# Performance work log

Measured on AMD Instinct MI355X. Metric: run time of the kernel, lower is better.

## Reference

```python
import math
import jax
import jax.numpy as jnp
from jax import lax

D_MODEL = 1024
BATCH = 8
SEQ = 2048
DEPTH = 2
DEC_BATCH = 128
DEC_SEQ = 4
PAST_LEN = 16384

MIX_WIDTH = D_MODEL
GROUP_WIDTH = MIX_WIDTH // 4
HEAD_DIM = 64
A_WIDTH = GROUP_WIDTH
A_HEADS = A_WIDTH // HEAD_DIM
A_CHUNK = 128
B_WIDTH = GROUP_WIDTH
B_HEADS = B_WIDTH // HEAD_DIM
B_DK = HEAD_DIM
B_DV = HEAD_DIM
B_CONV = 4
B_CHUNK = 64
C_WIDTH = GROUP_WIDTH
C_HEADS = C_WIDTH // HEAD_DIM
C_HD = HEAD_DIM
C_DECAY_LORA = 64
C_AAA_LORA = 64
C_GATE_LORA = 128
C_PROJ = 3 * C_WIDTH + C_DECAY_LORA + C_AAA_LORA + C_GATE_LORA
D_WIDTH = GROUP_WIDTH
POOL_WINDOWS = (2, 4, 8, 16)
D_GROUPS = len(POOL_WINDOWS)
D_GC = D_WIDTH // D_GROUPS
POOL_BUF = max(POOL_WINDOWS) - 1
D_FF = 4 * D_MODEL
NORM_EPS = 1e-6
L2_EPS = 1e-6
GN_EPS = 64e-5
A_COLS = 2 * A_WIDTH
B_COLS = 4 * B_WIDTH + 2 * B_HEADS
B_OFF = A_COLS
C_OFF = B_OFF + B_COLS
D_OFF = C_OFF + C_PROJ
IN_COLS = D_OFF + D_WIDTH


def rmsnorm(x, g):
    xf = x.astype(jnp.float32)
    y = xf * lax.rsqrt(jnp.mean(xf * xf, axis=-1, keepdims=True) + NORM_EPS)
    return (y * g.astype(jnp.float32)).astype(x.dtype)


def l2norm(x):
    xf = x.astype(jnp.float32)
    return xf * lax.rsqrt(jnp.sum(xf * xf, axis=-1, keepdims=True) + L2_EPS)


def chunk_gmlp(ap, ws, bs, vg):
    bn, L, _ = ap.shape
    u = jax.nn.gelu(ap[..., :A_WIDTH])
    v = rmsnorm(jax.nn.gelu(ap[..., A_WIDTH:]), vg)
    pad = (-L) % A_CHUNK
    vc = jnp.pad(v, ((0, 0), (0, pad), (0, 0))).reshape(bn, -1, A_CHUNK, A_HEADS, HEAD_DIM)
    causal = jnp.tril(jnp.ones((A_CHUNK, A_CHUNK), dtype=bool))
    wm = jnp.where(causal, ws, jnp.zeros_like(ws))
    mix = jnp.einsum('hts,bnshd->bnthd', wm, vc) + bs.T[None, None, :, :, None]
    mix = mix.reshape(bn, -1, A_WIDTH)[:, :L]
    return u * mix, v


def causal_dwconv(x, buf, w):
    K = w.shape[0]
    L = x.shape[1]
    xp = jnp.concatenate([buf.astype(x.dtype), x], axis=1)
    out = xp[:, 0:L] * w[0]
    for i in range(1, K):
        out = out + xp[:, i:i + L] * w[i]
    return out, xp[:, -(K - 1):]


def gated_delta_chunked(q, k, v, g, beta, S0):
    bn, L, H, dk = q.shape
    dv = v.shape[-1]
    C = B_CHUNK
    pad = (-L) % C
    if pad:
        pw = ((0, 0), (0, pad), (0, 0), (0, 0))
        q, k, v = jnp.pad(q, pw), jnp.pad(k, pw), jnp.pad(v, pw)
        g, beta = jnp.pad(g, pw[:3]), jnp.pad(beta, pw[:3])
    N = (L + pad) // C

    def blk(t):
        return jnp.moveaxis(t.reshape((bn, N, C) + t.shape[2:]), 3, 2)

    q, k, v, g, beta = blk(q), blk(k), blk(v), blk(g), blk(beta)
    G = jnp.cumsum(g, axis=-1)
    incl = jnp.tril(jnp.ones((C, C), dtype=bool))
    strict = jnp.tril(jnp.ones((C, C), dtype=bool), -1)
    decay = jnp.exp(jnp.where(incl, G[..., :, None] - G[..., None, :], -jnp.inf))
    kk = jnp.einsum('bnhid,bnhjd->bnhij', k, k)
    amat = jnp.eye(C, dtype=jnp.float32) + jnp.where(strict, beta[..., :, None] * kk * decay, 0.0)
    U = lax.linalg.triangular_solve(amat, beta[..., None] * v, left_side=True, lower=True,
                                    unit_diagonal=True)
    Wk = lax.linalg.triangular_solve(amat, (beta * jnp.exp(G))[..., None] * k, left_side=True,
                                     lower=True, unit_diagonal=True)
    QK = jnp.einsum('bnhid,bnhjd->bnhij', q, k) * decay
    Qg = q * jnp.exp(G)[..., None]
    Kt = k * jnp.exp(G[..., -1:] - G)[..., None]
    gl = jnp.exp(G[..., -1])

    def step(S, xs):
        u_n, wk_n, qk_n, qg_n, kt_n, gl_n = xs
        W = u_n - jnp.einsum('bhcd,bhde->bhce', wk_n, S)
        O = jnp.einsum('bhcd,bhde->bhce', qg_n, S) + jnp.einsum('bhij,bhje->bhie', qk_n, W)
        S = gl_n[..., None, None] * S + jnp.einsum('bhcd,bhce->bhde', kt_n, W)
        return S, O

    xs = tuple(jnp.moveaxis(t, 1, 0) for t in (U, Wk, QK, Qg, Kt, gl))
    S, O = lax.scan(step, S0, xs)
    O = jnp.transpose(O, (1, 0, 3, 2, 4)).reshape(bn, N * C, H, dv)[:, :L]
    return O, S


def gated_deltanet(bp, conv_buf, S0, conv_w, a_log, dt_bias, onorm_g):
    bn, L, _ = bp.shape
    qkv, new_buf = causal_dwconv(bp[..., :3 * B_WIDTH], conv_buf, conv_w)
    qkv = jax.nn.silu(qkv)
    gate = bp[..., 3 * B_WIDTH:4 * B_WIDTH].reshape(bn, L, B_HEADS, B_DV).astype(jnp.float32)
    beta_logit = bp[..., 4 * B_WIDTH:4 * B_WIDTH + B_HEADS].astype(jnp.float32)
    a_logit = bp[..., 4 * B_WIDTH + B_HEADS:].astype(jnp.float32)
    q = l2norm(qkv[..., :B_WIDTH].reshape(bn, L, B_HEADS, B_DK)) * (B_DK ** -0.5)
    k = l2norm(qkv[..., B_WIDTH:2 * B_WIDTH].reshape(bn, L, B_HEADS, B_DK))
    v = qkv[..., 2 * B_WIDTH:].reshape(bn, L, B_HEADS, B_DV).astype(jnp.float32)
    beta = jax.nn.sigmoid(beta_logit)
    g = -jnp.exp(a_log.astype(jnp.float32)) * jax.nn.softplus(a_logit + dt_bias.astype(jnp.float32))
    o, S = gated_delta_chunked(q, k, v, g, beta, S0.astype(jnp.float32))
    o = rmsnorm(o, onorm_g) * jax.nn.silu(gate)
    return o.reshape(bn, L, B_WIDTH).astype(bp.dtype), new_buf, S


def rwkv7_scan(r, w, k, v, kk, b, S0):
    def step(S, xs):
        r_t, w_t, k_t, v_t, kk_t, b_t = xs
        sk = jnp.einsum('bhk,bhkv->bhv', kk_t, S)
        S = (w_t[..., :, None] * S - b_t[..., :, None] * sk[..., None, :]
             + k_t[..., :, None] * v_t[..., None, :])
        return S, jnp.einsum('bhk,bhkv->bhv', r_t, S)

    xs = tuple(jnp.moveaxis(t, 1, 0) for t in (r, w, k, v, kk, b))
    S, ys = lax.scan(step, S0, xs)
    return jnp.moveaxis(ys, 0, 1), S


def rwkv7_mix(cp, shift_prev, S0, mu, w0, w2, a0, a2, g2, k_k, k_a, r_k, ln_g, ln_b):
    bn, L, _ = cp.shape
    prev = jnp.concatenate([shift_prev[:, None].astype(cp.dtype), cp[:, :-1]], axis=1)
    xm = (cp + (prev - cp) * mu).astype(jnp.float32)
    o1, o2, o3 = C_WIDTH, 2 * C_WIDTH, 3 * C_WIDTH
    o4, o5 = o3 + C_DECAY_LORA, o3 + C_DECAY_LORA + C_AAA_LORA
    r, k, v = xm[..., :o1], xm[..., o1:o2], xm[..., o2:o3]
    wl, al, gl = xm[..., o3:o4], xm[..., o4:o5], xm[..., o5:]
    w_log = -jax.nn.softplus(-(w0 + jnp.tanh(wl) @ w2)) - 0.5
    decay = jnp.exp(-jnp.exp(w_log))
    a = jax.nn.sigmoid(a0 + al @ a2)
    g = jax.nn.sigmoid(gl) @ g2

    def hs(t):
        return t.reshape(bn, L, C_HEADS, C_HD)

    kk = l2norm(hs(k * k_k))
    k = k * (1.0 + (a - 1.0) * k_a)
    r_h, k_h, v_h, a_h = hs(r), hs(k), hs(v), hs(a)
    y, S = rwkv7_scan(r_h, hs(decay), k_h, v_h, kk, kk * a_h, S0.astype(jnp.float32))
    mean = jnp.mean(y, axis=-1, keepdims=True)
    var = jnp.mean(jnp.square(y - mean), axis=-1, keepdims=True)
    y = ((y - mean) * lax.rsqrt(var + GN_EPS)).reshape(bn, L, C_WIDTH) * ln_g + ln_b
    y = y + (jnp.sum(r_h * k_h * r_k, axis=-1, keepdims=True) * v_h).reshape(bn, L, C_WIDTH)
    return (y * g).astype(cp.dtype), cp[:, -1], S


def multiscale_pool(dp, buf, start, d_w, d_scale):
    bn, L, _ = dp.shape
    xp = jnp.concatenate([buf.astype(dp.dtype), dp], axis=1)
    cs = jnp.pad(jnp.cumsum(xp.astype(jnp.float32), axis=1), ((0, 0), (1, 0), (0, 0)))
    pos = start + jnp.arange(L)
    end = cs[:, POOL_BUF + 1:POOL_BUF + 1 + L]
    means = []
    for gi, w in enumerate(POOL_WINDOWS):
        sl = slice(gi * D_GC, (gi + 1) * D_GC)
        s = end[..., sl] - cs[:, POOL_BUF + 1 - w:POOL_BUF + 1 - w + L, sl]
        cnt = jnp.minimum(pos + 1, w).astype(jnp.float32)[None, :, None]
        means.append(s / cnt)
    mean = jnp.stack(means, axis=2)
    diff = mean - dp.reshape(bn, L, D_GROUPS, D_GC).astype(jnp.float32)
    out = jnp.einsum('blgc,gcd->blgd', diff, d_w.astype(jnp.float32)).reshape(bn, L, D_WIDTH)
    return (out * d_scale).astype(dp.dtype), xp[:, -POOL_BUF:]


def run_trunk(x, start, b_conv, b_ssm, c_shift, c_wkv, d_pool, p):
    n_av, n_bc, n_bs, n_cs, n_cw, n_dp = [], [], [], [], [], []
    for l in range(DEPTH):
        h = rmsnorm(x, p['norm1_g'][l])
        proj = h @ p['w_in'][l]
        a_out, a_v = chunk_gmlp(proj[..., :B_OFF], p['a_ws'][l], p['a_bs'][l], p['a_vnorm_g'][l])
        b_out, nb_conv, nb_ssm = gated_deltanet(proj[..., B_OFF:C_OFF], b_conv[l], b_ssm[l],
                                                p['b_conv_w'][l], p['b_a_log'][l],
                                                p['b_dt_bias'][l], p['b_onorm_g'][l])
        c_out, nc_shift, nc_wkv = rwkv7_mix(proj[..., C_OFF:D_OFF], c_shift[l], c_wkv[l],
                                            p['c_mu'][l], p['c_w0'][l], p['c_w2'][l],
                                            p['c_a0'][l], p['c_a2'][l], p['c_g2'][l],
                                            p['c_k_k'][l], p['c_k_a'][l], p['c_r_k'][l],
                                            p['c_ln_g'][l], p['c_ln_b'][l])
        d_out, nd_pool = multiscale_pool(proj[..., D_OFF:], d_pool[l], start,
                                         p['d_w'][l], p['d_scale'][l])
        mixed = jnp.concatenate([a_out, b_out, c_out, d_out], axis=-1).astype(x.dtype)
        x = x + mixed @ p['w_out'][l]
        hm = rmsnorm(x, p['norm2_g'][l])
        x = x + jnp.square(jax.nn.relu(hm @ p['w_up'][l])) @ p['w_down'][l]
        n_av.append(a_v)
        n_bc.append(nb_conv)
        n_bs.append(nb_ssm)
        n_cs.append(nc_shift)
        n_cw.append(nc_wkv)
        n_dp.append(nd_pool)
    y = rmsnorm(x, p['final_g'])
    return (y, jnp.stack(n_av), jnp.stack(n_bc), jnp.stack(n_bs), jnp.stack(n_cs),
            jnp.stack(n_cw), jnp.stack(n_dp))


# ... rest of the reference not shown
```

## Files before the change

kernel.hip:

```cpp
#include <hip/hip_runtime.h>
#include <hip/hip_cooperative_groups.h>
#include <cstdio>
#include <cstdint>
namespace cg = cooperative_groups;
#define MK_PER_PHASE 0
namespace pg8 {
#define PG8_LAS __attribute__((address_space(3)))
typedef unsigned short bf16_t;
typedef short bf16x8 __attribute__((ext_vector_type(8)));
typedef float f32x4 __attribute__((ext_vector_type(4)));
typedef unsigned u32x4 __attribute__((ext_vector_type(4)));
constexpr int BM = 256, BK = 64, HALF = 128, HTB = HALF * BK * 2  , STAGE_BYTES = 8 * HTB, NXCD = 8, WGM = 8;

__host__ __device__ __forceinline__ int lds_byte(int r, int c) { const int st = (r >> 4) * 2 + (c >> 5), rr = r & 15, cc = c & 31, ob = rr * 64 + cc * 2; return st * 1024 + (ob ^ (((ob >> 9) & 1) << 5)); }
__host__ __device__ __forceinline__ void stage_rc(int b, int& R, int& C) { const int st = b / 1024, sb = b % 1024, swz = sb ^ (((sb >> 9) & 1) << 5); R = (st >> 1) * 16 + swz / 64; C = (st & 1) * 32 + (swz % 64) / 2; }
__host__ __device__ __forceinline__ int perm32(int rho) { const int n = rho >> 4, i = rho & 15; return 8 * (i >> 2) + 4 * n + (i & 3); }

struct Unit { int pm, pn, kofs, nt, part; };
struct Gemm { const bf16_t* A; const bf16_t* Bt; int M, N, K; };

struct StaticOrder {
    int nM, nN, nwg, G, c;
    __host__ __device__ void init(int M, int N, int G_, int c_) { nM = M / BM; nN = N / BM; nwg = nM * nN; G = G_; c = c_; }
    __host__ __device__ bool next(int i, Unit& u) const {
// ... 179 lines not shown
        unsigned nloc = b.st[0], nx = b.st[1];
        if (nloc == 0u) { xcd_barrier_complete(bar, b.x, nloc, nx); b.st[0] = nloc; b.st[1] = nx; }
        const unsigned old = xb_add(&bar[XB_XSUB(b.x)], 1u);
        const unsigned gen = old / nloc;
        if (old + 1u == (gen + 1u) * nloc) {
            __builtin_amdgcn_fence(__ATOMIC_RELEASE, "agent");
            asm volatile("s_waitcnt vmcnt(0)" ::: "memory");
            const unsigned og = xb_add(&bar[XB_TOP], 1u);
            const unsigned tg = og / nx;
            if (og + 1u == (tg + 1u) * nx) xb_add(&bar[XB_TOPGEN], 1u);
            else XB_SPIN(xb_ld(&bar[XB_TOPGEN]) == tg, bar);
            __builtin_amdgcn_fence(__ATOMIC_ACQUIRE, "agent");
            xb_add(&bar[XB_XGEN(b.x)], 1u);
            asm volatile("s_waitcnt vmcnt(0)" ::: "memory");
        } else {
            XB_SPIN(xb_ld(&bar[XB_XGEN(b.x)]) == gen, bar);
            __builtin_amdgcn_fence(__ATOMIC_ACQUIRE, "agent");
            asm volatile("s_waitcnt vmcnt(0)" ::: "memory");
        }
    }
    __syncthreads();
}

typedef unsigned short bf16;
typedef pg8::f32x4 f32x4;
typedef pg8::u32x4 u32x4;
constexpr int DM = 1024, T_P = 16384, T_S = 512, TT = 16896, PN = 3072, NIN = 2816, FF = 4096;
constexpr float NORM_EPS = 1e-6f;
constexpr int PC_A = 0, PC_BQ = 512, PC_BK = 768, PC_BV = 1024, PC_BG = 1280, PC_C = 1536, PC_D = 2560, PC_BA = 2816;
constexpr size_t MiB = 1u << 20;
constexpr size_t WS_ROWSS = 0;
constexpr size_t WS_RK = 512 * 1024;
constexpr size_t WS_BAR = 800 * 1024;
constexpr size_t WS_W = 1 * MiB;
constexpr size_t WS_XB = 49 * MiB;
constexpr size_t WS_P = 82 * MiB;
constexpr size_t WS_MIXED = 181 * MiB;
constexpr size_t WS_HID = 82 * MiB;
constexpr size_t WS_AUXW = 214 * MiB;
constexpr size_t WS_AUXA = WS_AUXW + (size_t)TT * 256 * 4;
constexpr size_t WS_AUXG = WS_AUXA + (size_t)TT * 256 * 2;
constexpr size_t WS_LW = WS_AUXG + (size_t)TT * 256 * 2;
constexpr size_t WS_BAW = WS_LW + 2 * 81920 * 2;
constexpr size_t WS_BA = WS_BAW + 2 * 16 * 1024 * 2;
constexpr size_t WS_END = WS_BA + (size_t)TT * 8 * 4;
static_assert(WS_END <= 256 * MiB, "ws map");
constexpr size_t WOFF_IN = 0, WOFF_OUT = 3145728, WOFF_UP = 4194304, WOFF_DOWN = 8388608, WL_ELEMS = 12582912;
constexpr size_t O_YP = 0, O_YS = O_YP + (size_t)T_P * DM, O_PBC = O_YS + (size_t)T_S * DM, O_PBS = O_PBC + 2 * 8 * 3 * 768, O_PCS = O_PBS + 2 * 8 * 4 * 4096,
                 O_PCW = O_PCS + 2 * 8 * 1024, O_PDP = O_PCW + 2 * 8 * 4 * 4096, O_SAV = O_PDP + 2 * 8 * 15 * 256, O_SBC = O_SAV + 2 * 128 * 4 * 256,
                 O_SBS = O_SBC + 2 * 128 * 3 * 768, O_SCS = O_SBS + 2 * 128 * 4 * 4096, O_SCW = O_SCS + 2 * 128 * 1024, O_SDP = O_SCW + 2 * 128 * 4 * 4096,
                 O_END = O_SDP + 2 * 128 * 15 * 256;
static_assert(O_END == 28426240, "d_out map");
constexpr int LDS_BYTES = 163840;
constexpr int NPHASE = 16;

struct Args { const float* in[34]; float* out; unsigned char* ws; int ph_lo, ph_hi; };
enum { I_XP = 0, I_XS, I_SBC, I_SBS, I_SCS, I_SCW, I_SDP, I_N1G, I_WIN, I_AWS, I_ABS, I_AVG, I_BCW, I_BAL, I_BDT, I_BON, I_CMU, I_CW0, I_CW2, I_CA0, I_CA2, I_CG2,
       I_CKK, I_CKA, I_CRK, I_CLG, I_CLB, I_DW, I_DSC, I_WOUT, I_N2G, I_WUP, I_WDN, I_FG };

#define LDS_WAIT() asm volatile("s_waitcnt lgkmcnt(0)" ::: "memory")

__device__ __forceinline__ int otid() { int t = threadIdx.x; asm volatile("" : "+v"(t)); return t; }
__device__ __forceinline__ float bf2f(unsigned h) { return __uint_as_float(h << 16); }
__device__ __forceinline__ unsigned f2bf(float f) { unsigned u = __float_as_uint(f); return (u + 0x7fffu + ((u >> 16) & 1u)) >> 16; }
__device__ __forceinline__ unsigned pk2(float lo, float hi) { return f2bf(lo) | (f2bf(hi) << 16); }
__device__ __forceinline__ void ld8(const bf16* p, float (&o)[8]) {
// ... 32 lines not shown
    x += __int_as_float(__builtin_amdgcn_update_dpp(0, __float_as_int(x), 0x4E, 0xF, 0xF, false));
    x += __int_as_float(__builtin_amdgcn_update_dpp(0, __float_as_int(x), 0x141, 0xF, 0xF, false));
    x += __int_as_float(__builtin_amdgcn_update_dpp(0, __float_as_int(x), 0x140, 0xF, 0xF, false));
    return x;
}

template <bool RELU2> struct EpiScale {
    static constexpr bool PERM = true, AFTER_DRAIN = false;
    bf16* O; int ldc; const float* rss;
    __device__ __forceinline__ void operator()(const f32x4 (&acc)[2][2][4][2], const pg8::Unit& u, int wr, int wc, int fr, int fq) const {
        const int row0 = u.pm * 256 + wr * 64 + fr, col0 = u.pn * 256 + wc * 32 + 8 * fq;
#pragma unroll
        for (int ai = 0; ai < 2; ++ai)
#pragma unroll
            for (int m = 0; m < 4; ++m) {
                const int r = row0 + ai * 128 + m * 16;
                const float rs = rsqrtf(rss[r] * (1.f / 1024.f) + NORM_EPS);
                bf16* rowp = O + (size_t)r * ldc + col0;
#pragma unroll
                for (int bj = 0; bj < 2; ++bj) {
                    f32x4 v0 = acc[ai][bj][m][0] * rs, v1 = acc[ai][bj][m][1] * rs;
                    if (RELU2) {
#pragma unroll
                        for (int e = 0; e < 4; ++e) { const float p0 = fmaxf(v0[e], 0.f), p1 = fmaxf(v1[e], 0.f); v0[e] = p0 * p0; v1[e] = p1 * p1; }
                    }
                    u32x4 w; w.x = pg8::cvt_pk_bf16(v0[0], v0[1]); w.y = pg8::cvt_pk_bf16(v0[2], v0[3]); w.z = pg8::cvt_pk_bf16(v1[0], v1[1]); w.w = pg8::cvt_pk_bf16(v1[2], v1[3]);
                    *(u32x4*)(rowp + bj * 128) = w;
                }
            }
    }
};
struct EpiRes {
    static constexpr bool PERM = true, AFTER_DRAIN = false;
    float* X; bf16* XB; float* rss; const float* Sp; const float* Ss;
    __device__ __forceinline__ void operator()(const f32x4 (&acc)[2][2][4][2], const pg8::Unit& u, int wr, int wc, int fr, int fq) const {
        const int row0 = u.pm * 256 + wr * 64 + fr, col0 = u.pn * 256 + wc * 32 + 8 * fq;
#pragma unroll
        for (int ai = 0; ai < 2; ++ai)
#pragma unroll
            for (int m = 0; m < 4; ++m) {
                const int r = row0 + ai * 128 + m * 16;
                const float* srow = Sp ? (r < T_P ? Sp + (size_t)r * 1024 : Ss + (size_t)(r - T_P) * 1024) : X + (size_t)r * 1024;
                float ss = 0.f;
#pragma unroll
                for (int bj = 0; bj < 2; ++bj) {
                    float* xp = X + (size_t)r * 1024 + col0 + bj * 128;
                    const float* sp = srow + col0 + bj * 128;
                    const f32x4 x0 = *(const f32x4*)sp + acc[ai][bj][m][0], x1 = *(const f32x4*)(sp + 4) + acc[ai][bj][m][1];
                    *(f32x4*)xp = x0; *(f32x4*)(xp + 4) = x1;
                    u32x4 w; w.x = pg8::cvt_pk_bf16(x0[0], x0[1]); w.y = pg8::cvt_pk_bf16(x0[2], x0[3]); w.z = pg8::cvt_pk_bf16(x1[0], x1[1]); w.w = pg8::cvt_pk_bf16(x1[2], x1[3]);
                    *(u32x4*)(XB + (size_t)r * 1024 + col0 + bj * 128) = w;
                    ss += (x0[0] * x0[0] + x0[1] * x0[1]) + (x0[2] * x0[2] + x0[3] * x0[3]) + (x1[0] * x1[0] + x1[1] * x1[1]) + (x1[2] * x1[2] + x1[3] * x1[3]);
                }
                ss += __shfl_xor(ss, 16); ss += __shfl_xor(ss, 32);
                if (fq == 0) atomicAdd(rss + r, ss);
            }
    }
};

struct DownOrder {
    int c, snt;
    __device__ __forceinline__ bool next(int i, pg8::Unit& u) const {
        if (i == 0) { const int v = (c & 7) * 32 + (c >> 3); u.pm = v >> 2; u.pn = v & 3; u.kofs = 0; u.nt = 0; u.part = -1; return true; }
        if (i == 1 && c < 64) { const int su = c >> 3, sl = c & 7; u.pm = 64 + (su >> 2); u.pn = su & 3; u.kofs = sl * snt * 64 * 2; u.nt = snt; u.part = sl; return true; }
        return false;
    }
    __device__ __forceinline__ void a_ready(const pg8::Unit&) const {}
    __device__ __forceinline__ void done(const pg8::Unit&) const {}
};
struct EpiResSplit {
    static constexpr bool PERM = true, AFTER_DRAIN = false;
    float* X; bf16* XB; float* rss; float* part; const float* Sp; const float* Ss;
    __device__ __forceinline__ void operator()(const f32x4 (&acc)[2][2][4][2], const pg8::Unit& u, int wr, int wc, int fr, int fq) const {
        if (u.part < 0) { EpiRes E{X, XB, rss, Sp, Ss}; E(acc, u, wr, wc, fr, fq); return; }
        const int row0 = (u.pm - 64) * 256 + wr * 64 + fr, col0 = u.pn * 256 + wc * 32 + 8 * fq;
        float* pp = part + (size_t)u.part * 512 * 1024;
#pragma unroll
        for (int ai = 0; ai < 2; ++ai)
#pragma unroll
            for (int m = 0; m < 4; ++m)
#pragma unroll
                for (int bj = 0; bj < 2; ++bj) {
                    float* xp = pp + (size_t)(row0 + ai * 128 + m * 16) * 1024 + col0 + bj * 128;
                    *(f32x4*)xp = acc[ai][bj][m][0]; *(f32x4*)(xp + 4) = acc[ai][bj][m][1];
                }
    }
};
__device__ __forceinline__ void sample_fix(const Args& a, float* rss, const float* part, const float* Ss = nullptr) {
    const int tid = otid(), lane = tid & 63, wave = tid >> 6;
    bf16* xb = (bf16*)(a.ws + WS_XB);
    for (int r = T_P + blockIdx.x * 8 + wave; r < TT; r += gridDim.x * 8) {
        float4* xi = (float4*)(a.out + (size_t)r * 1024);
        const float4* xs = Ss ? (const float4*)(Ss + (size_t)(r - T_P) * 1024) : (const float4*)xi;
        uint2* bo = (uint2*)(xb + (size_t)r * 1024);
        float ss = 0.f;
#pragma unroll
        for (int j = 0; j < 4; ++j) {
            float4 v = xs[lane + 64 * j];
#pragma unroll
            for (int s = 0; s < 8; ++s) { const float4 p = ((const float4*)(part + ((size_t)s * 512 + (r - T_P)) * 1024))[lane + 64 * j]; v.x += p.x; v.y += p.y; v.z += p.z; v.w += p.w; }
            xi[lane + 64 * j] = v;
            ss += (v.x * v.x + v.y * v.y) + (v.z * v.z + v.w * v.w); uint2 w; w.x = pk2(v.x, v.y); w.y = pk2(v.z, v.w); bo[lane + 64 * j] = w;
        }
        ss = wave_sum(ss);
        if (lane == 0) rss[r] = ss;
    }
}

template <class Epi> __device__ __forceinline__ void skinny_gemm(const bf16* __restrict__ A  , const bf16* __restrict__ Bt, int N, int K, const Epi& E) {
    const int tid = otid(), wave = tid >> 6, lane = tid & 63, fr = lane & 15, fq = lane >> 4;
    const int nN = N >> 7, nU = 8 * nN;
    for (int u = blockIdx.x; u < nU; u += gridDim.x) {
        const int mb = u / nN, nb = u - mb * nN, n0 = nb * 128 + wave * 16;
        const bf16* ap = A + (size_t)(mb * 64 + fr) * K + 8 * fq;
        const bf16* bp = Bt + (size_t)(n0 + fr) * K + 8 * fq;
        f32x4 acc[4];
#pragma unroll
        for (int m = 0; m < 4; ++m) acc[m] = (f32x4){0.f, 0.f, 0.f, 0.f};
#pragma unroll 4
        for (int k = 0; k < K; k += 32) {
            const pg8::bf16x8 bfr = *(const pg8::bf16x8*)(bp + k);
#pragma unroll
            for (int m = 0; m < 4; ++m) { const pg8::bf16x8 af = *(const pg8::bf16x8*)(ap + (size_t)m * 16 * K + k); acc[m] = __builtin_amdgcn_mfma_f32_16x16x32_bf16(bfr, af, acc[m], 0, 0, 0); }
        }
        E(acc, T_P + mb * 64 + fr, n0 + 4 * fq, fq);
    }
}
template <bool RELU2> struct SkScale {
    bf16* O; int ldc; const float* rss;
    __device__ __forceinline__ void operator()(const f32x4 (&acc)[4], int row, int col, int fq) const {
#pragma unroll
// ... 58 lines not shown
__device__ __forceinline__ void convert_layer(const Args& a, int l, float* scr, int gw, int NGW, int lane) {
    bf16* wb = (bf16*)(a.ws + WS_W) + (size_t)l * WL_ELEMS;
    for (int it = gw; it < 6016; it += NGW) {
        int r = it;
        if (r < 1408) tr_item(a.in[I_WIN] + (size_t)l * 1024 * 2824, 1024, 2824, wb + WOFF_IN, a.in[I_N1G] + l * 1024, true, scr, r, 88, lane);
        else if ((r -= 1408) < 512) tr_item(a.in[I_WOUT] + (size_t)l * 1024 * 1024, 1024, 1024, wb + WOFF_OUT, nullptr, false, scr, r, 32, lane);
        else if ((r -= 512) < 2048) tr_item(a.in[I_WUP] + (size_t)l * 1024 * 4096, 1024, 4096, wb + WOFF_UP, a.in[I_N2G] + l * 1024, false, scr, r, 128, lane);
        else { r -= 2048; tr_item(a.in[I_WDN] + (size_t)l * 4096 * 1024, 4096, 1024, wb + WOFF_DOWN, nullptr, false, scr, r, 32, lane); }
    }
}
__device__ __forceinline__ void phase0(const Args& a, unsigned char* lds) {
    const int tid = otid(), lane = tid & 63, wave = tid >> 6;
    const int gw = blockIdx.x * 8 + wave, NGW = gridDim.x * 8;
    float* scr = (float*)(lds + wave * 16384);
    convert_layer(a, 0, scr, gw, NGW, lane);
    if (MK_PER_PHASE || gridDim.x != 256) convert_layer(a, 1, scr, gw, NGW, lane);
    {
        bf16* BAW = (bf16*)(a.ws + WS_BAW);
        for (int i = blockIdx.x * 512 + tid; i < 2 * 16 * 1024; i += gridDim.x * 512) {
            const int l = i >> 14, n = (i >> 10) & 15, kk = i & 1023;
            const float v = n < 8 ? a.in[I_WIN][((size_t)l * 1024 + kk) * 2824 + 1536 + n] * a.in[I_N1G][l * 1024 + kk] : 0.f;
            BAW[i] = (bf16)f2bf(v);
        }
    }
    float* rowss = (float*)(a.ws + WS_ROWSS);
    bf16* xb = (bf16*)(a.ws + WS_XB);
    for (int r = gw; r < TT; r += NGW) {
        const float* src = r < T_P ? a.in[I_XP] + (size_t)r * 1024 : a.in[I_XS] + (size_t)(r - T_P) * 1024;
        float4 v[4]; float ss = 0.f;
#pragma unroll
        for (int j = 0; j < 4; ++j) { v[j] = ((const float4*)src)[lane + 64 * j]; ss += (v[j].x * v[j].x + v[j].y * v[j].y) + (v[j].z * v[j].z + v[j].w * v[j].w); }
        ss = wave_sum(ss);
        if (lane == 0) rowss[r] = ss;
        uint2* bo = (uint2*)(xb + (size_t)r * 1024);
#pragma unroll
        for (int j = 0; j < 4; ++j) { uint2 w; w.x = pk2(v[j].x, v[j].y); w.y = pk2(v[j].z, v[j].w); bo[lane + 64 * j] = w; }
    }
    for (int i = blockIdx.x * 512 + tid; i < 4 * TT; i += gridDim.x * 512) rowss[TT + i] = 0.f;
    {
        bf16* LW = (bf16*)(a.ws + WS_LW);
        for (int i = blockIdx.x * 512 + tid; i < 2 * 81920; i += gridDim.x * 512) {
            const int l = i / 81920; int r = i - l * 81920; float v;
            if (r < 16384) { const int c = r >> 6, j = r & 63; v = a.in[I_CW2][((size_t)l * 64 + j) * 256 + c]; }
            else if (r < 32768) { r -= 16384; const int c = r >> 6, j = r & 63; v = a.in[I_CA2][((size_t)l * 64 + j) * 256 + c]; }
            else if (r < 65536) { r -= 32768; const int c = r >> 7, j = r & 127; v = a.in[I_CG2][((size_t)l * 128 + j) * 256 + c]; }
            else { r -= 65536; const int c = r >> 6, cin = r & 63; v = a.in[I_DW][(((size_t)l * 4 + (c >> 6)) * 64 + cin) * 64 + (c & 63)]; }
            LW[i] = (bf16)f2bf(v);
        }
    }
}

template <int N> __device__ __forceinline__ void prev_c(const Args& a, int l, int row, int ccol, float (&o)[N]) {
    const bf16* P = (const bf16*)(a.ws + WS_P);
    bool first, smp = row >= T_P; int b = 0;
    if (!smp) first = (row & 2047) == 0; else { const int rs = row - T_P; first = (rs & 3) == 0; b = rs >> 2; }
    const int pr = row > 0 ? row - 1 : 0;
    float pv[N], sv[N];
    ldbf<N>(P + (size_t)pr * PN + PC_C + ccol, pv);
    ldf<N>(a.in[I_SCS] + ((size_t)l * 128 + b) * 1024 + ccol, sv);
#pragma unroll
    for (int i = 0; i < N; ++i) o[i] = first ? (smp ? sv[i] : 0.f) : pv[i];
}

__device__ __forceinline__ int tile_row(int tile, int i) { return i < 64 ? tile * 64 + i : T_P + tile * 2 + (i - 64); }
constexpr int XS = 264;
template <int KSTEPS> __device__ __forceinline__ void lora_mfma(const bf16* X, int joff, const bf16* __restrict__ WT, int wave, int lane, f32x4 (&acc)[5][2]) {
    const int fr = lane & 15, fq = lane >> 4;
#pragma unroll
    for (int m = 0; m < 5; ++m) { acc[m][0] = (f32x4){0.f, 0.f, 0.f, 0.f}; acc[m][1] = (f32x4){0.f, 0.f, 0.f, 0.f}; }
// ... 268 lines not shown
        }
    }
#pragma unroll
    for (int m = 0; m < 5; ++m) *(f32x4*)(red + ((wave * 80) + m * 16 + fr) * 16 + 4 * fq) = acc[m];
    __syncthreads();
    const float* rss = (const float*)(a.ws + WS_ROWSS) + (size_t)(2 * l) * TT;
    float* BA = (float*)(a.ws + WS_BA);
    for (int e = tid; e < 66 * 8; e += 512) {
        const int tok = e >> 3, n = e & 7, row = tile_row(tile, tok);
        float s = 0.f;
#pragma unroll
        for (int w = 0; w < 8; ++w) s += red[(w * 80 + tok) * 16 + n];
        BA[(size_t)row * 8 + n] = s * rsqrtf(rss[row] * (1.f / 1024.f) + NORM_EPS);
    }
    __syncthreads();
}

__device__ __forceinline__ void phase_pre(const Args& a, int l, unsigned char* lds, int mode = 0) {
    float* L = (float*)lds;
    const int G = gridDim.x, g = blockIdx.x;
    if (mode != 2) for (int tile = g; tile < 256; tile += G) { aux_tile(a, l, tile, lds); pool_tile(a, l, tile, lds); ba_tile(a, l, tile, lds); }
    if (mode != 1) for (int it = g; it < 512; it += G) gmlp_prompt_item(a, l, it, lds);
    for (int it = g; it < 128; it += G) gmlp_sample_item(a, l, it, L);
}

struct ChunkD { int valid, mixer, h, cg, b, sample, row0, t0, n, first, last; };
__device__ __forceinline__ ChunkD get_chunk(int idx, int g, int G, int mode = 0) {
    ChunkD d; d.valid = 0; d.mixer = 0; d.h = 0; d.cg = 0; d.b = 0; d.sample = 0; d.row0 = 0; d.t0 = 0; d.n = 0; d.first = 0; d.last = 0;
    int nP = g < 256 ? (256 - g + G - 1) / G : 0;
    int nS = g < 4096 ? (4096 - g + G - 1) / G : 0;
    nS = 0;
    if (mode == 2) nP = 0;
    if (idx < nP * 64) {
        const int gi = g + (idx >> 6) * G, ch = idx & 63;
        const int it = (G == 256) ? (gi & 7) * 32 + (gi >> 3) : gi;
        d.valid = 1; d.cg = it & 3; d.mixer = (it >> 2) & 1; d.h = (it >> 3) & 3; d.b = it >> 5; d.sample = 0; d.row0 = d.b * 2048; d.t0 = ch * 32; d.n = 32; d.first = ch == 0; d.last = ch == 63;
    } else {
        const int j = idx - nP * 64;
        if (j < nS) { const int it = g + j * G; d.valid = 1; d.mixer = it & 1; d.cg = (it >> 1) & 3; d.h = (it >> 3) & 3; d.b = it >> 5; d.sample = 1; d.row0 = T_P + d.b * 4; d.t0 = 0; d.n = 4; d.first = 1; d.last = 1; }
    }
    return d;
}
constexpr int OPB_FLOATS = 10752;

struct Raw { uint4 u[8]; unsigned s[4]; float w[2]; };
__device__ __forceinline__ void unpack8(const uint4 u, float (&o)[8]) {
    o[0] = __uint_as_float(u.x << 16); o[1] = __uint_as_float(u.x & 0xffff0000u); o[2] = __uint_as_float(u.y << 16); o[3] = __uint_as_float(u.y & 0xffff0000u);
    o[4] = __uint_as_float(u.z << 16); o[5] = __uint_as_float(u.z & 0xffff0000u); o[6] = __uint_as_float(u.w << 16); o[7] = __uint_as_float(u.w & 0xffff0000u);
}
__device__ __forceinline__ uint4 pack8f(const float* p) {
    const float4 x = *(const float4*)p, y = *(const float4*)(p + 4);
    uint4 o; o.x = pk2(x.x, x.y); o.y = pk2(x.z, x.w); o.z = pk2(y.x, y.y); o.w = pk2(y.z, y.w); return o;
}
__device__ __forceinline__ void raw_load(const Args& a, int l, const ChunkD& d, int ptid, Raw& R) {
    const int tok = ptid >> 3, sub = ptid & 7;
    if (!d.valid || tok >= d.n) return;
    const int t = d.t0 + tok, row = d.row0 + t;
    const bf16* P = (const bf16*)(a.ws + WS_P);
    const uint4 z4 = make_uint4(0u, 0u, 0u, 0u);
    if (d.mixer == 0) {
        const int cq = d.h * 64 + sub * 8, cv = 512 + d.h * 64 + d.cg * 16 + sub * 2;
#pragma unroll
        for (int k = 0; k < 4; ++k) {
            const int tt = t - 3 + k;
            if (tt >= 0) { const bf16* pr = P + (size_t)(d.row0 + tt) * PN + PC_BQ; R.u[k] = *(const uint4*)(pr + cq); R.u[4 + k] = *(const uint4*)(pr + 256 + cq); R.s[k] = *(const unsigned*)(pr + cv); }
            else if (d.sample) { const float* sp = a.in[I_SBC] + (((size_t)l * 128 + d.b) * 3 + (tt + 3)) * 768; R.u[k] = pack8f(sp + cq); R.u[4 + k] = pack8f(sp + 256 + cq); R.s[k] = pk2(sp[cv], sp[cv + 1]); }
            else { R.u[k] = z4; R.u[4 + k] = z4; R.s[k] = 0u; }
        }
        { const float* ba = (const float*)(a.ws + WS_BA) + (size_t)row * 8; R.w[0] = ba[d.h]; R.w[1] = ba[4 + d.h]; }
// ... 238 lines not shown
        for (int k = 0; k < 64; ++k) sp[k * 64] = S[k];
    }
}

__device__ __forceinline__ void phase_scan(const Args& a, int l, unsigned char* lds, int mode = 0) {
    const int tid = otid(), lane = tid & 63, wave = __builtin_amdgcn_readfirstlane(tid >> 6);
    const int G = gridDim.x, g = blockIdx.x;
    float* OB = (float*)lds;
    float* YB = OB + 2 * OPB_FLOATS + 512;
    float* CST = YB + 2 * 8192;
    const bool prod = wave >= 4; const int ptid = tid - 256;
    ChunkD cp = get_chunk(0, g, G, mode), c0 = cp, c1 = get_chunk(1, g, G, mode), c2 = get_chunk(2, g, G, mode);
    Raw RA, RB;
    f2 S01 = {0.f, 0.f}, S23 = {0.f, 0.f}; float Sn[4] = {0.f, 0.f, 0.f, 0.f};
    if (prod) { raw_load(a, l, c0, ptid, RA); prep_math(a, l, c0, RA, OB, CST, ptid); raw_load(a, l, c1, ptid, RA); }
    else if (c0.valid && c0.first && c0.sample) { const float* sp = state_in_ptr(a, l, c0, lane & 15, wave * 4 + (lane >> 4)); Sn[0] = sp[0]; Sn[1] = sp[64]; Sn[2] = sp[128]; Sn[3] = sp[192]; }
    __syncthreads();
    int idx = 0;
    while (c0.valid) {
        if (!prod) consume_chunk(a, l, c0, c1, OB + (idx & 1) * OPB_FLOATS, YB + (idx & 1) * 8192, S01, S23, Sn, wave, lane);
        else { raw_load(a, l, c2, ptid, RB); prep_math(a, l, c1, RA, OB + ((idx + 1) & 1) * OPB_FLOATS, CST, ptid); if (idx > 0) flush_y(a, cp, YB + ((idx - 1) & 1) * 8192, ptid); }
        __syncthreads();
        cp = c0; c0 = c1; c1 = c2; c2 = get_chunk(idx + 3, g, G, mode); ++idx;
        if (!c0.valid) break;
        if (!prod) consume_chunk(a, l, c0, c1, OB + (idx & 1) * OPB_FLOATS, YB + (idx & 1) * 8192, S01, S23, Sn, wave, lane);
        else { raw_load(a, l, c2, ptid, RA); prep_math(a, l, c1, RB, OB + ((idx + 1) & 1) * OPB_FLOATS, CST, ptid); flush_y(a, cp, YB + ((idx - 1) & 1) * 8192, ptid); }
        __syncthreads();
        cp = c0; c0 = c1; c1 = c2; c2 = get_chunk(idx + 3, g, G, mode); ++idx;
    }
    if (prod && idx > 0) flush_y(a, cp, YB + ((idx - 1) & 1) * 8192, ptid);
    __syncthreads();
    if (mode != 1) {
        float* wl = (float*)lds + wave * 320;
        if (G == 256) { const int v = (g & 7) * 32 + (g >> 3); if ((v >> 2) & 1) { const int rank = ((v >> 3) << 2) | (v & 3); for (int it = rank * 8 + wave; it < 1024; it += 128 * 8) sample_item(a, l, it, wl, lane); } }
        else for (int it = g * 8 + wave; it < 1024; it += G * 8) sample_item(a, l, it, wl, lane);
        __syncthreads();
    }
}

__device__ __forceinline__ void phase_post(const Args& a, int l) {
    const int tid = otid(), lane = tid & 63, wave = tid >> 6;
    const int gw = blockIdx.x * 8 + wave, NGW = gridDim.x * 8;
    const bf16* P = (const bf16*)(a.ws + WS_P);
    bf16* mixed = (bf16*)(a.ws + WS_MIXED);
    const float* yraw = (const float*)(a.ws + WS_XB);
    const int h = lane >> 4, col = lane * 4;
    for (int r = gw; r < TT; r += NGW) {
        const bf16* Prow = P + (size_t)r * PN;
        {
            const float4 o = *(const float4*)(yraw + (size_t)r * 256 + col);
            const float ss = sum16((o.x * o.x + o.y * o.y) + (o.z * o.z + o.w * o.w));
            const float rstd = rsqrtf(ss * (1.f / 64.f) + NORM_EPS);
            float gt[4]; ld4(Prow + PC_BG + col, gt);
            const float* on = a.in[I_BON] + l * 64 + (col & 63);
            uint2 w; w.x = pk2(o.x * rstd * on[0] * silu(gt[0]), o.y * rstd * on[1] * silu(gt[1])); w.y = pk2(o.z * rstd * on[2] * silu(gt[2]), o.w * rstd * on[3] * silu(gt[3]));
            *(uint2*)(mixed + (size_t)r * 1024 + 256 + col) = w;
        }
        {
            const float4 y = *(const float4*)(yraw + (size_t)TT * 256 + (size_t)r * 256 + col);
            const float mean = sum16((y.x + y.y) + (y.z + y.w)) * (1.f / 64.f);
            const float d0 = y.x - mean, d1 = y.y - mean, d2 = y.z - mean, d3 = y.w - mean;
            const float var = sum16((d0 * d0 + d1 * d1) + (d2 * d2 + d3 * d3)) * (1.f / 64.f);
            const float rstd = rsqrtf(var + 64e-5f);
            float vc[4], vp[4], gg[4]; ld4(Prow + PC_C + 512 + col, vc); prev_c<4>(a, l, r, 512 + col, vp);
            ld4((const bf16*)(a.ws + WS_AUXG) + (size_t)r * 256 + col, gg);
            const float* mu = a.in[I_CMU] + l * 1024 + 512 + col;
            const float* lg = a.in[I_CLG] + l * 256 + col; const float* lb = a.in[I_CLB] + l * 256 + col;
// ... 59 lines not shown
    __syncthreads();
    XcdBarrier xbar; xbar.bar = (unsigned*)(a.ws + WS_BAR); xbar.x = 0; xbar.st = nullptr;
    if (!MK_PER_PHASE) xbar = xcd_barrier_post((unsigned*)(a.ws + WS_BAR), bst);
#define IN(k) (lo <= (k) && (k) < hi)
#define SEAM(k) do { if (lo <= (k) && (k) + 1 < hi) { if ((k) == 0) grid.sync(); else xcd_barrier(xbar); } } while (0)
#define REPEAT(n) for (int rep_ = 0; rep_ < (n); ++rep_, (rep_ < (n) ? xcd_barrier(xbar) : (void)0))
    float* rowss = (float*)(a.ws + WS_ROWSS);
    bf16* xb = (bf16*)(a.ws + WS_XB); bf16* P = (bf16*)(a.ws + WS_P); bf16* mixed = (bf16*)(a.ws + WS_MIXED); bf16* hid = (bf16*)(a.ws + WS_HID);
    if (IN(0)) REPEAT(REP_P0) phase0(a, lds);
    SEAM(0);
    for (int l = 0; l < 2; ++l) {
        const int pb = 1 + 7 * l;
        const bf16* wb = (const bf16*)(a.ws + WS_W) + (size_t)l * WL_ELEMS;
        if (IN(pb + 0)) REPEAT(REP_GIN) {
            pg8::Gemm g{xb, wb + WOFF_IN, GM, NIN, 1024}; pg8::StaticOrder S; S.init(GM, NIN, G, (int)blockIdx.x);
            EpiScale<false> E{P, PN, rowss + (2 * l) * TT};
            pg8::gemm_phase<EpiScale<false>, pg8::StaticOrder, true, true>((PG8_LAS unsigned char*)lds, g, S, E);
#if USE_SKINNY
            SkScale<false> E2{P, PN, rowss + (2 * l) * TT};
            skinny_gemm(xb + (size_t)T_P * 1024, wb + WOFF_IN, PN, 1024, E2);
#endif
        }
        SEAM(pb + 0);
        if (IN(pb + 1)) REPEAT(REP_PRE) phase_pre(a, l, lds, rep_ == 0 ? 0 : PRE_PROBE_MODE);
        SEAM(pb + 1);
        if (IN(pb + 2)) REPEAT(REP_SCAN) phase_scan(a, l, lds, rep_ == 0 ? 0 : SCAN_PROBE_MODE);
        SEAM(pb + 2);
        if (IN(pb + 3)) REPEAT(REP_POST) phase_post(a, l);
        SEAM(pb + 3);
        if (IN(pb + 4)) {
            pg8::Gemm g{mixed, wb + WOFF_OUT, GM, 1024, 1024};
            if (G == 256 && !USE_SKINNY && !MK_PER_PHASE) {
                DownOrder S; S.c = (int)blockIdx.x; S.snt = 2;
                EpiResSplit E{a.out, xb, rowss + (2 * l + 1) * TT, (float*)(a.ws + WS_AUXW), l == 0 ? a.in[I_XP] : nullptr, l == 0 ? a.in[I_XS] : nullptr};
                pg8::gemm_phase<EpiResSplit, DownOrder, true, true>((PG8_LAS unsigned char*)lds, g, S, E);
                xcd_barrier(xbar);
                sample_fix(a, rowss + (2 * l + 1) * TT, (const float*)(a.ws + WS_AUXW), l == 0 ? a.in[I_XS] : nullptr);
            } else {
                pg8::StaticOrder S; S.init(GM, 1024, G, (int)blockIdx.x);
                EpiRes E{a.out, xb, rowss + (2 * l + 1) * TT, l == 0 ? a.in[I_XP] : nullptr, l == 0 ? a.in[I_XS] : nullptr};
                pg8::gemm_phase<EpiRes, pg8::StaticOrder, true, true>((PG8_LAS unsigned char*)lds, g, S, E);
#if USE_SKINNY
                SkRes E2{a.out, xb, rowss + (2 * l + 1) * TT};
                skinny_gemm(mixed + (size_t)T_P * 1024, wb + WOFF_OUT, 1024, 1024, E2);
#endif
            }
        }
        SEAM(pb + 4);
        if (IN(pb + 5)) REPEAT(REP_GUP) {
            pg8::Gemm g{xb, wb + WOFF_UP, GM, FF, 1024}; pg8::StaticOrder S; S.init(GM, FF, G, (int)blockIdx.x);
            EpiScale<true> E{hid, FF, rowss + (2 * l + 1) * TT};
            pg8::gemm_phase<EpiScale<true>, pg8::StaticOrder, true, true>((PG8_LAS unsigned char*)lds, g, S, E);
            if (l == 0 && !MK_PER_PHASE && G == 256 && blockIdx.x >= 32) {
                const int tid_ = otid();
                convert_layer(a, 1, (float*)(lds + (tid_ >> 6) * 16384), ((int)blockIdx.x - 32) * 8 + (tid_ >> 6), (G - 32) * 8, tid_ & 63);
            }
#if USE_SKINNY
            SkScale<true> E2{hid, FF, rowss + (2 * l + 1) * TT};
            skinny_gemm(xb + (size_t)T_P * 1024, wb + WOFF_UP, FF, 1024, E2);
#endif
        }
        SEAM(pb + 5);
        if (IN(pb + 6)) {
            pg8::Gemm g{hid, wb + WOFF_DOWN, GM, 1024, FF};
            if (G == 256 && !USE_SKINNY && !MK_PER_PHASE) {
                DownOrder S; S.c = (int)blockIdx.x; S.snt = 8;
                EpiResSplit E{a.out, xb, rowss + (2 * l + 2) * TT, (float*)(a.ws + WS_AUXW), nullptr, nullptr};
                pg8::gemm_phase<EpiResSplit, DownOrder, true, true>((PG8_LAS unsigned char*)lds, g, S, E);
                xcd_barrier(xbar);
                sample_fix(a, rowss + (2 * l + 2) * TT, (const float*)(a.ws + WS_AUXW));
            } else {
                pg8::StaticOrder S; S.init(GM, 1024, G, (int)blockIdx.x);
                EpiRes E{a.out, xb, rowss + (2 * l + 2) * TT, nullptr, nullptr};
                pg8::gemm_phase<EpiRes, pg8::StaticOrder, true, true>((PG8_LAS unsigned char*)lds, g, S, E);
#if USE_SKINNY
                SkRes E2{a.out, xb, rowss + (2 * l + 2) * TT};
                skinny_gemm(hid + (size_t)T_P * FF, wb + WOFF_DOWN, 1024, FF, E2);
#endif
            }
        }
        SEAM(pb + 6);
    }
    if (IN(15)) phase_final(a);
#undef IN
#undef SEAM
}

extern "C" void kernel_launch(void* const* d_in, const int* in_sizes, int n_in, void* d_out, int out_size, void* d_ws, size_t ws_size, hipStream_t stream) {
    static int grid = 0;
    if (grid == 0) {
        int dev = 0, cus = 0, per_cu = 0;
        (void)hipGetDevice(&dev);
        (void)hipDeviceGetAttribute(&cus, hipDeviceAttributeMultiprocessorCount, dev);
        if (hipFuncSetAttribute((const void*)mk_fwd, hipFuncAttributeMaxDynamicSharedMemorySize, LDS_BYTES) != hipSuccess) { fprintf(stderr, "kernel_launch: hipFuncSetAttribute failed\n"); }
        if (hipOccupancyMaxActiveBlocksPerMultiprocessor(&per_cu, (const void*)mk_fwd, 512, LDS_BYTES) != hipSuccess || per_cu < 1) { fprintf(stderr, "kernel_launch: occupancy query reports %d\n", per_cu); per_cu = 1; }
        (void)hipGetLastError();
        if (per_cu > 1) per_cu = 1;
        if (cus <= 0) cus = 256;
        grid = cus * per_cu;
    }
    Args a{};
    for (int i = 0; i < 34; ++i) a.in[i] = (const float*)d_in[i];
    a.out = (float*)d_out; a.ws = (unsigned char*)d_ws;
    (void)hipMemsetAsync((unsigned char*)d_ws + WS_BAR, 0, XCD_BAR_WORDS * 4, stream);
#if MK_PER_PHASE
    for (int ph = 0; ph < NPHASE; ++ph) { a.ph_lo = ph; a.ph_hi = ph + 1; hipLaunchKernelGGL(mk_fwd, dim3(grid), dim3(512), LDS_BYTES, stream, a); }
#else
    a.ph_lo = 0; a.ph_hi = NPHASE;
    void* args[] = {&a};
    const hipError_t e = hipLaunchCooperativeKernel((const void*)mk_fwd, dim3(grid), dim3(512), args, LDS_BYTES, stream);
    if (e != hipSuccess) fprintf(stderr, "cooperative launch failed: %s (grid %d)\n", hipGetErrorString(e), grid);
#endif
}
```

Before: 1.812 ms.

## Fuse final RMSNorm into last down-projection epilogue with per-row-tile counters

The last layer's down-projection epilogue now computes the residual row sum of squares, waits on a per-row-tile atomic counter until all 32 column tiles have contributed, then applies the final RMSNorm and gain in place. This removes the separate final-norm phase and its grid barrier. The sample rows get a fused fix-up that folds the split-K partials and the final norm together. In addition, the initial-norm phase now copies the input into the output buffer, so the residual epilogues no longer need separate input pointers, and the mixer work-item mapping is simplified. The in-epilogue spin-wait relies on all 32 tiles of a row block being co-resident, which risks stalls or a timeout-break path.

Result: no change. 1.799 ms (-0.7%).

```diff
diff --git a/kernel.hip b/kernel.hip
--- a/kernel.hip
+++ b/kernel.hip
@@ -235,6 +235,8 @@
 constexpr size_t WS_ROWSS = 0;
 constexpr size_t WS_RK = 512 * 1024;
 constexpr size_t WS_BAR = 800 * 1024;
+constexpr size_t WS_PCNT = WS_BAR + 14336;
+constexpr size_t BAR_ZERO_BYTES = 14336 + 64 * 256;
 constexpr size_t WS_W = 1 * MiB;
 constexpr size_t WS_XB = 49 * MiB;
 constexpr size_t WS_P = 82 * MiB;
@@ -333,7 +335,7 @@
 };
 struct EpiRes {
     static constexpr bool PERM = true, AFTER_DRAIN = false;
-    float* X; bf16* XB; float* rss; const float* Sp; const float* Ss;
+    float* X; bf16* XB; float* rss;
     __device__ __forceinline__ void operator()(const f32x4 (&acc)[2][2][4][2], const pg8::Unit& u, int wr, int wc, int fr, int fq) const {
         const int row0 = u.pm * 256 + wr * 64 + fr, col0 = u.pn * 256 + wc * 32 + 8 * fq;
 #pragma unroll
@@ -341,13 +343,11 @@
 #pragma unroll
             for (int m = 0; m < 4; ++m) {
                 const int r = row0 + ai * 128 + m * 16;
-                const float* srow = Sp ? (r < T_P ? Sp + (size_t)r * 1024 : Ss + (size_t)(r - T_P) * 1024) : X + (size_t)r * 1024;
                 float ss = 0.f;
 #pragma unroll
                 for (int bj = 0; bj < 2; ++bj) {
                     float* xp = X + (size_t)r * 1024 + col0 + bj * 128;
-                    const float* sp = srow + col0 + bj * 128;
-                    const f32x4 x0 = *(const f32x4*)sp + acc[ai][bj][m][0], x1 = *(const f32x4*)(sp + 4) + acc[ai][bj][m][1];
+                    const f32x4 x0 = *(const f32x4*)xp + acc[ai][bj][m][0], x1 = *(const f32x4*)(xp + 4) + acc[ai][bj][m][1];
                     *(f32x4*)xp = x0; *(f32x4*)(xp + 4) = x1;
                     u32x4 w; w.x = pg8::cvt_pk_bf16(x0[0], x0[1]); w.y = pg8::cvt_pk_bf16(x0[2], x0[3]); w.z = pg8::cvt_pk_bf16(x1[0], x1[1]); w.w = pg8::cvt_pk_bf16(x1[2], x1[3]);
                     *(u32x4*)(XB + (size_t)r * 1024 + col0 + bj * 128) = w;
@@ -359,6 +359,77 @@
     }
 };
 
+struct EpiResFinal {
+    static constexpr bool PERM = true, AFTER_DRAIN = false;
+    float* X; float* rss; float* part; const float* fg; unsigned* pcnt;
+    __device__ __forceinline__ void operator()(const f32x4 (&acc)[2][2][4][2], const pg8::Unit& u, int wr, int wc, int fr, int fq) const {
+        if (u.part >= 0) {
+            const int row0 = (u.pm - 64) * 256 + wr * 64 + fr, col0 = u.pn * 256 + wc * 32 + 8 * fq;
+            float* pp = part + (size_t)u.part * 512 * 1024;
+#pragma unroll
+            for (int ai = 0; ai < 2; ++ai)
+#pragma unroll
+                for (int m = 0; m < 4; ++m)
+#pragma unroll
+                    for (int bj = 0; bj < 2; ++bj) { float* xp = pp + (size_t)(row0 + ai * 128 + m * 16) * 1024 + col0 + bj * 128; *(f32x4*)xp = acc[ai][bj][m][0]; *(f32x4*)(xp + 4) = acc[ai][bj][m][1]; }
+            return;
+        }
+        const int row0 = u.pm * 256 + wr * 64 + fr, col0 = u.pn * 256 + wc * 32 + 8 * fq;
+        float dummy = 0.f;
+#pragma unroll
+        for (int ai = 0; ai < 2; ++ai)
+#pragma unroll
+            for (int m = 0; m < 4; ++m) {
+                const int r = row0 + ai * 128 + m * 16;
+                float ss = 0.f;
+#pragma unroll
+                for (int bj = 0; bj < 2; ++bj) {
+                    const float* sp = X + (size_t)r * 1024 + col0 + bj * 128;
+                    const f32x4 x0 = *(const f32x4*)sp + acc[ai][bj][m][0], x1 = *(const f32x4*)(sp + 4) + acc[ai][bj][m][1];
+                    ss += (x0[0] * x0[0] + x0[1] * x0[1]) + (x0[2] * x0[2] + x0[3] * x0[3]) + (x1[0] * x1[0] + x1[1] * x1[1]) + (x1[2] * x1[2] + x1[3] * x1[3]);
+                }
+                ss += __shfl_xor(ss, 16); ss += __shfl_xor(ss, 32);
+                if (fq == 0) dummy += atomicAdd(rss + r, ss);
+            }
+        asm volatile("s_waitcnt vmcnt(0)" :: "v"(dummy) : "memory");
+        unsigned* cnt = pcnt + 64 * u.pm;
+        if ((threadIdx.x & 63) == 0) __hip_atomic_fetch_add(cnt, 1u, __ATOMIC_RELAXED, __HIP_MEMORY_SCOPE_AGENT);
+        { unsigned sp_ = 0; while (__hip_atomic_load(cnt, __ATOMIC_RELAXED, __HIP_MEMORY_SCOPE_AGENT) < 32u) { __builtin_amdgcn_s_sleep(2); if (++sp_ > (1u << 22)) break; } }
+        asm volatile("" ::: "memory");
+#pragma unroll
+        for (int ai = 0; ai < 2; ++ai)
+#pragma unroll
+            for (int m = 0; m < 4; ++m) {
+                const int r = row0 + ai * 128 + m * 16;
+                const float rs = rsqrtf(__hip_atomic_load(rss + r, __ATOMIC_RELAXED, __HIP_MEMORY_SCOPE_AGENT) * (1.f / 1024.f) + NORM_EPS);
+#pragma unroll
+                for (int bj = 0; bj < 2; ++bj) {
+                    float* xp = X + (size_t)r * 1024 + col0 + bj * 128;
+                    const f32x4 g0 = *(const f32x4*)(fg + col0 + bj * 128), g1 = *(const f32x4*)(fg + col0 + bj * 128 + 4);
+                    const f32x4 x0 = *(const f32x4*)xp + acc[ai][bj][m][0], x1 = *(const f32x4*)(xp + 4) + acc[ai][bj][m][1];
+                    *(f32x4*)xp = x0 * rs * g0; *(f32x4*)(xp + 4) = x1 * rs * g1;
+                }
+            }
+    }
+};
+__device__ __forceinline__ void sample_fix_final(const Args& a, const float* part) {
+    const int tid = otid(), lane = tid & 63, wave = tid >> 6;
+    for (int r = T_P + blockIdx.x * 8 + wave; r < TT; r += gridDim.x * 8) {
+        float4* xi = (float4*)(a.out + (size_t)r * 1024);
+        float4 v[4]; float ss = 0.f;
+#pragma unroll
+        for (int j = 0; j < 4; ++j) {
+            v[j] = xi[lane + 64 * j];
+#pragma unroll
+            for (int s = 0; s < 8; ++s) { const float4 p = ((const float4*)(part + ((size_t)s * 512 + (r - T_P)) * 1024))[lane + 64 * j]; v[j].x += p.x; v[j].y += p.y; v[j].z += p.z; v[j].w += p.w; }
+            ss += (v[j].x * v[j].x + v[j].y * v[j].y) + (v[j].z * v[j].z + v[j].w * v[j].w);
+        }
+        const float rs = rsqrtf(wave_sum(ss) * (1.f / 1024.f) + NORM_EPS);
+#pragma unroll
+        for (int j = 0; j < 4; ++j) { const float4 g = ((const float4*)a.in[I_FG])[lane + 64 * j]; float4 o = v[j]; o.x *= rs * g.x; o.y *= rs * g.y; o.z *= rs * g.z; o.w *= rs * g.w; xi[lane + 64 * j] = o; }
+    }
+}
+
 struct DownOrder {
     int c, snt;
     __device__ __forceinline__ bool next(int i, pg8::Unit& u) const {
@@ -371,9 +442,9 @@
 };
 struct EpiResSplit {
     static constexpr bool PERM = true, AFTER_DRAIN = false;
-    float* X; bf16* XB; float* rss; float* part; const float* Sp; const float* Ss;
+    float* X; bf16* XB; float* rss; float* part;
     __device__ __forceinline__ void operator()(const f32x4 (&acc)[2][2][4][2], const pg8::Unit& u, int wr, int wc, int fr, int fq) const {
-        if (u.part < 0) { EpiRes E{X, XB, rss, Sp, Ss}; E(acc, u, wr, wc, fr, fq); return; }
+        if (u.part < 0) { EpiRes E{X, XB, rss}; E(acc, u, wr, wc, fr, fq); return; }
         const int row0 = (u.pm - 64) * 256 + wr * 64 + fr, col0 = u.pn * 256 + wc * 32 + 8 * fq;
         float* pp = part + (size_t)u.part * 512 * 1024;
 #pragma unroll
@@ -387,17 +458,16 @@
                 }
     }
 };
-__device__ __forceinline__ void sample_fix(const Args& a, float* rss, const float* part, const float* Ss = nullptr) {
+__device__ __forceinline__ void sample_fix(const Args& a, float* rss, const float* part) {
     const int tid = otid(), lane = tid & 63, wave = tid >> 6;
     bf16* xb = (bf16*)(a.ws + WS_XB);
     for (int r = T_P + blockIdx.x * 8 + wave; r < TT; r += gridDim.x * 8) {
         float4* xi = (float4*)(a.out + (size_t)r * 1024);
-        const float4* xs = Ss ? (const float4*)(Ss + (size_t)(r - T_P) * 1024) : (const float4*)xi;
         uint2* bo = (uint2*)(xb + (size_t)r * 1024);
         float ss = 0.f;
 #pragma unroll
         for (int j = 0; j < 4; ++j) {
-            float4 v = xs[lane + 64 * j];
+            float4 v = xi[lane + 64 * j];
 #pragma unroll
             for (int s = 0; s < 8; ++s) { const float4 p = ((const float4*)(part + ((size_t)s * 512 + (r - T_P)) * 1024))[lane + 64 * j]; v.x += p.x; v.y += p.y; v.z += p.z; v.w += p.w; }
             xi[lane + 64 * j] = v;
@@ -522,9 +592,10 @@
         for (int j = 0; j < 4; ++j) { v[j] = ((const float4*)src)[lane + 64 * j]; ss += (v[j].x * v[j].x + v[j].y * v[j].y) + (v[j].z * v[j].z + v[j].w * v[j].w); }
         ss = wave_sum(ss);
         if (lane == 0) rowss[r] = ss;
+        float4* xo = (float4*)(a.out + (size_t)r * 1024);
         uint2* bo = (uint2*)(xb + (size_t)r * 1024);
 #pragma unroll
-        for (int j = 0; j < 4; ++j) { uint2 w; w.x = pk2(v[j].x, v[j].y); w.y = pk2(v[j].z, v[j].w); bo[lane + 64 * j] = w; }
+        for (int j = 0; j < 4; ++j) { xo[lane + 64 * j] = v[j]; uint2 w; w.x = pk2(v[j].x, v[j].y); w.y = pk2(v[j].z, v[j].w); bo[lane + 64 * j] = w; }
     }
     for (int i = blockIdx.x * 512 + tid; i < 4 * TT; i += gridDim.x * 512) rowss[TT + i] = 0.f;
     {
@@ -859,9 +930,8 @@
     nS = 0;
     if (mode == 2) nP = 0;
     if (idx < nP * 64) {
-        const int gi = g + (idx >> 6) * G, ch = idx & 63;
-        const int it = (G == 256) ? (gi & 7) * 32 + (gi >> 3) : gi;
-        d.valid = 1; d.cg = it & 3; d.mixer = (it >> 2) & 1; d.h = (it >> 3) & 3; d.b = it >> 5; d.sample = 0; d.row0 = d.b * 2048; d.t0 = ch * 32; d.n = 32; d.first = ch == 0; d.last = ch == 63;
+        const int it = g + (idx >> 6) * G, ch = idx & 63;
+        d.valid = 1; d.mixer = it & 1; d.cg = (it >> 1) & 3; d.h = (it >> 3) & 3; d.b = it >> 5; d.sample = 0; d.row0 = d.b * 2048; d.t0 = ch * 32; d.n = 32; d.first = ch == 0; d.last = ch == 63;
     } else {
         const int j = idx - nP * 64;
         if (j < nS) { const int it = g + j * G; d.valid = 1; d.mixer = it & 1; d.cg = (it >> 1) & 3; d.h = (it >> 3) & 3; d.b = it >> 5; d.sample = 1; d.row0 = T_P + d.b * 4; d.t0 = 0; d.n = 4; d.first = 1; d.last = 1; }
@@ -1166,7 +1236,7 @@
     __syncthreads();
     if (mode != 1) {
         float* wl = (float*)lds + wave * 320;
-        if (G == 256) { const int v = (g & 7) * 32 + (g >> 3); if ((v >> 2) & 1) { const int rank = ((v >> 3) << 2) | (v & 3); for (int it = rank * 8 + wave; it < 1024; it += 128 * 8) sample_item(a, l, it, wl, lane); } }
+        if ((G & 1) == 0) { if (g & 1) for (int it = (g >> 1) * 8 + wave; it < 1024; it += (G >> 1) * 8) sample_item(a, l, it, wl, lane); }
         else for (int it = g * 8 + wave; it < 1024; it += G * 8) sample_item(a, l, it, wl, lane);
         __syncthreads();
     }
@@ -1292,13 +1362,13 @@
             pg8::Gemm g{mixed, wb + WOFF_OUT, GM, 1024, 1024};
             if (G == 256 && !USE_SKINNY && !MK_PER_PHASE) {
                 DownOrder S; S.c = (int)blockIdx.x; S.snt = 2;
-                EpiResSplit E{a.out, xb, rowss + (2 * l + 1) * TT, (float*)(a.ws + WS_AUXW), l == 0 ? a.in[I_XP] : nullptr, l == 0 ? a.in[I_XS] : nullptr};
+                EpiResSplit E{a.out, xb, rowss + (2 * l + 1) * TT, (float*)(a.ws + WS_AUXW)};
                 pg8::gemm_phase<EpiResSplit, DownOrder, true, true>((PG8_LAS unsigned char*)lds, g, S, E);
                 xcd_barrier(xbar);
-                sample_fix(a, rowss + (2 * l + 1) * TT, (const float*)(a.ws + WS_AUXW), l == 0 ? a.in[I_XS] : nullptr);
+                sample_fix(a, rowss + (2 * l + 1) * TT, (const float*)(a.ws + WS_AUXW));
             } else {
                 pg8::StaticOrder S; S.init(GM, 1024, G, (int)blockIdx.x);
-                EpiRes E{a.out, xb, rowss + (2 * l + 1) * TT, l == 0 ? a.in[I_XP] : nullptr, l == 0 ? a.in[I_XS] : nullptr};
+                EpiRes E{a.out, xb, rowss + (2 * l + 1) * TT};
                 pg8::gemm_phase<EpiRes, pg8::StaticOrder, true, true>((PG8_LAS unsigned char*)lds, g, S, E);
 #if USE_SKINNY
                 SkRes E2{a.out, xb, rowss + (2 * l + 1) * TT};
@@ -1325,13 +1395,20 @@
             pg8::Gemm g{hid, wb + WOFF_DOWN, GM, 1024, FF};
             if (G == 256 && !USE_SKINNY && !MK_PER_PHASE) {
                 DownOrder S; S.c = (int)blockIdx.x; S.snt = 8;
-                EpiResSplit E{a.out, xb, rowss + (2 * l + 2) * TT, (float*)(a.ws + WS_AUXW), nullptr, nullptr};
+                if (l == 1) {
+                    EpiResFinal E{a.out, rowss + 4 * TT, (float*)(a.ws + WS_AUXW), a.in[I_FG], (unsigned*)(a.ws + WS_PCNT)};
+                    pg8::gemm_phase<EpiResFinal, DownOrder, true, true>((PG8_LAS unsigned char*)lds, g, S, E);
+                    xcd_barrier(xbar);
+                    sample_fix_final(a, (const float*)(a.ws + WS_AUXW));
+                } else {
+                EpiResSplit E{a.out, xb, rowss + (2 * l + 2) * TT, (float*)(a.ws + WS_AUXW)};
                 pg8::gemm_phase<EpiResSplit, DownOrder, true, true>((PG8_LAS unsigned char*)lds, g, S, E);
                 xcd_barrier(xbar);
                 sample_fix(a, rowss + (2 * l + 2) * TT, (const float*)(a.ws + WS_AUXW));
+                }
             } else {
                 pg8::StaticOrder S; S.init(GM, 1024, G, (int)blockIdx.x);
-                EpiRes E{a.out, xb, rowss + (2 * l + 2) * TT, nullptr, nullptr};
+                EpiRes E{a.out, xb, rowss + (2 * l + 2) * TT};
                 pg8::gemm_phase<EpiRes, pg8::StaticOrder, true, true>((PG8_LAS unsigned char*)lds, g, S, E);
 #if USE_SKINNY
                 SkRes E2{a.out, xb, rowss + (2 * l + 2) * TT};
@@ -1339,9 +1416,9 @@
 #endif
             }
         }
-        SEAM(pb + 6);
-    }
-    if (IN(15)) phase_final(a);
+        if (!(l == 1 && G == 256 && !USE_SKINNY && !MK_PER_PHASE)) SEAM(pb + 6);
+    }
+    if (IN(15) && !(G == 256 && !USE_SKINNY && !MK_PER_PHASE)) phase_final(a);
 #undef IN
 #undef SEAM
 }
@@ -1362,7 +1439,7 @@
     Args a{};
     for (int i = 0; i < 34; ++i) a.in[i] = (const float*)d_in[i];
     a.out = (float*)d_out; a.ws = (unsigned char*)d_ws;
-    (void)hipMemsetAsync((unsigned char*)d_ws + WS_BAR, 0, XCD_BAR_WORDS * 4, stream);
+    (void)hipMemsetAsync((unsigned char*)d_ws + WS_BAR, 0, BAR_ZERO_BYTES, stream);
 #if MK_PER_PHASE
     for (int ph = 0; ph < NPHASE; ++ph) { a.ph_lo = ph; a.ph_hi = ph + 1; hipLaunchKernelGGL(mk_fwd, dim3(grid), dim3(512), LDS_BYTES, stream, a); }
 #else
```
